# Optimization experiments

Hardware: AMD Instinct MI355X
Metric: run time of the kernel (lower is better)

Reference implementation:

```python
"""Hybrid decoder trunk: 4 layers of parallel head groups (Hymba-style).

Each layer: pre-RMSNorm -> ONE combined input projection whose columns are
partitioned between a multi-head latent attention (MLA) head group and a
stick-breaking attention head group (each with its own SiLU gate path) ->
per-group output RMSNorm * SiLU(gate) -> concatenation over head groups ->
ONE output projection -> residual add. 16 learned meta tokens are prepended
before layer 0 and dropped after the final RMSNorm.

Inputs:  x (BATCH, SEQ, D_MODEL) float32 plus per-layer weights stacked on a
         leading DEPTH axis.
Output:  (BATCH, SEQ, D_MODEL)
"""
import math
import jax, jax.numpy as jnp
from jax import lax
import numpy as np

D_MODEL = 4096
BATCH = 4
SEQ = 4096
DEPTH = 4

N_META = 16
D_MIX = D_MODEL
MLA_HEADS = D_MODEL // 256
MLA_NOPE = 128
MLA_ROPE = 64
MLA_V = 128
Q_LORA = D_MODEL // 4
KV_LORA = D_MODEL // 8
SB_HEADS = D_MODEL // 256
SB_HEAD_DIM = 128
W_MLA = MLA_HEADS * MLA_V
W_SB = SB_HEADS * SB_HEAD_DIM
BLOCK_Q = 128
ROPE_THETA = 10000.0
EPS = 1e-6
MLA_SCALE = 1.0 / math.sqrt(MLA_NOPE + MLA_ROPE)
SB_SCALE = 1.0 / math.sqrt(SB_HEAD_DIM)
IN_SIZES = (Q_LORA, KV_LORA, MLA_ROPE, W_MLA, W_SB, W_SB, W_SB, W_SB)
D_IN = Q_LORA + KV_LORA + MLA_ROPE + W_MLA + 4 * W_SB


def rms_norm(x, g):
    xf = x.astype(jnp.float32)
    y = xf * lax.rsqrt(jnp.mean(xf * xf, axis=-1, keepdims=True) + EPS)
    return (y * g.astype(jnp.float32)).astype(x.dtype)


def rope_tables(pos, dtype):
    inv_freq = ROPE_THETA ** (-jnp.arange(0, MLA_ROPE, 2, dtype=jnp.float32) / MLA_ROPE)
    ang = pos.astype(jnp.float32)[:, None] * inv_freq[None, :]
    return jnp.cos(ang).astype(dtype), jnp.sin(ang).astype(dtype)


def apply_rope(x, cos, sin):
    half = x.shape[-1] // 2
    x1, x2 = x[..., :half], x[..., half:]
    return jnp.concatenate([x1 * cos - x2 * sin, x2 * cos + x1 * sin], axis=-1)


def mla_block(q_nope, q_rope, k_nope, k_rope, v, q_pos, k_pos):
    s = (jnp.einsum('bqhd,bkhd->bhqk', q_nope, k_nope, preferred_element_type=jnp.float32)
         + jnp.einsum('bqhr,bkr->bhqk', q_rope, k_rope, preferred_element_type=jnp.float32))
    s = s * MLA_SCALE
    causal = k_pos[None, :] <= q_pos[:, None]
    s = jnp.where(causal, s, -jnp.inf)
    p = jax.nn.softmax(s, axis=-1)
    return jnp.einsum('bhqk,bkhd->bqhd', p.astype(v.dtype), v)


def sb_block(q, k, v, q_pos, k_pos):
    z = jnp.einsum('bqhd,bkhd->bhqk', q, k, preferred_element_type=jnp.float32) * SB_SCALE
    strict = k_pos[None, :] < q_pos[:, None]
    log_beta = jax.nn.log_sigmoid(z)
    log_one_minus = jnp.where(strict, jax.nn.log_sigmoid(-z), 0.0)
    log_remaining = lax.cumsum(log_one_minus, axis=3, reverse=True) - log_one_minus
    a = jnp.where(strict, jnp.exp(log_beta + log_remaining), 0.0)
    return jnp.einsum('bhqk,bkhd->bqhd', a.astype(v.dtype), v)


def blocked_attention(block_fn, qs, kvs, pos):
    """Sweep queries in blocks: the meta tokens form their own leading block of
    N_META queries (keys = meta tokens only); the real tokens follow in blocks
    of BLOCK_Q queries against all keys with a causal mask."""
    B, L = qs[0].shape[0], qs[0].shape[1]
    meta_out = block_fn(*[a[:, :N_META] for a in qs], *[a[:, :N_META] for a in kvs],
                        pos[:N_META], pos[:N_META])
    n_blk = (L - N_META) // BLOCK_Q

    def to_blocks(a):
        r = a[:, N_META:].reshape((B, n_blk, BLOCK_Q) + a.shape[2:])
        return jnp.moveaxis(r, 1, 0)

    q_blocks = tuple(to_blocks(a) for a in qs)
    pos_blocks = pos[N_META:].reshape(n_blk, BLOCK_Q)

    def body(args):
        *qb, pb = args
        return block_fn(*qb, *kvs, pb, pos)

    out = lax.map(body, (*q_blocks, pos_blocks))
    out = jnp.moveaxis(out, 0, 1).reshape((B, L - N_META) + out.shape[3:])
    return jnp.concatenate([meta_out, out], axis=1)


def hybrid_layer(h, g_norm, w_in, g_q, g_kv, w_uq, w_ukv, g_out_mla, g_out_sb, w_o,
                 cos, sin, pos):
    B, L, _ = h.shape
    u = rms_norm(h, g_norm)
    proj = u @ w_in
    split_points = tuple(int(v) for v in np.cumsum(IN_SIZES)[:-1])
    c_q, c_kv, k_r, z_mla, q_sb, k_sb, v_sb, z_sb = jnp.split(proj, split_points, axis=-1)

    q = (rms_norm(c_q, g_q) @ w_uq).reshape(B, L, MLA_HEADS, MLA_NOPE + MLA_ROPE)
    q_nope = q[..., :MLA_NOPE]
    q_rope = apply_rope(q[..., MLA_NOPE:], cos[:, None, :], sin[:, None, :])
    kv = (rms_norm(c_kv, g_kv) @ w_ukv).reshape(B, L, MLA_HEADS, MLA_NOPE + MLA_V)
    k_nope, v_mla = kv[..., :MLA_NOPE], kv[..., MLA_NOPE:]
    k_rope = apply_rope(k_r, cos, sin)
    y_mla = blocked_attention(mla_block, (q_nope, q_rope), (k_nope, k_rope, v_mla), pos)
    y_mla = y_mla.reshape(B, L, W_MLA)

    q_s = q_sb.reshape(B, L, SB_HEADS, SB_HEAD_DIM)
    k_s = k_sb.reshape(B, L, SB_HEADS, SB_HEAD_DIM)
    v_s = v_sb.reshape(B, L, SB_HEADS, SB_HEAD_DIM)
    y_sb = blocked_attention(sb_block, (q_s,), (k_s, v_s), pos).reshape(B, L, W_SB)

    y = jnp.concatenate([rms_norm(y_mla, g_out_mla) * jax.nn.silu(z_mla),
                         rms_norm(y_sb, g_out_sb) * jax.nn.silu(z_sb)], axis=-1)
    return h + y @ w_o


def setup_inputs(seed: int = 0) -> dict:
    key = jax.random.key(seed)
    ks = jax.random.split(key, 13)
    f32 = jnp.float32
    x = jax.random.normal(ks[0], (BATCH, SEQ, D_MODEL), f32)
    meta_tokens = jax.random.normal(ks[1], (N_META, D_MODEL), f32)
    g_norm = 1.0 + 0.02 * jax.random.normal(ks[2], (DEPTH, D_MODEL), f32)
    w_in = jax.random.normal(ks[3], (DEPTH, D_MODEL, D_IN), f32) * D_MODEL ** -0.5
    g_q = 1.0 + 0.02 * jax.random.normal(ks[4], (DEPTH, Q_LORA), f32)
    g_kv = 1.0 + 0.02 * jax.random.normal(ks[5], (DEPTH, KV_LORA), f32)
    w_uq = jax.random.normal(ks[6], (DEPTH, Q_LORA, MLA_HEADS * (MLA_NOPE + MLA_ROPE)), f32) * Q_LORA ** -0.5
    w_ukv = jax.random.normal(ks[7], (DEPTH, KV_LORA, MLA_HEADS * (MLA_NOPE + MLA_V)), f32) * KV_LORA ** -0.5
    g_out_mla = 1.0 + 0.02 * jax.random.normal(ks[8], (DEPTH, W_MLA), f32)
    g_out_sb = 1.0 + 0.02 * jax.random.normal(ks[9], (DEPTH, W_SB), f32)
    w_o = jax.random.normal(ks[10], (DEPTH, D_MIX, D_MODEL), f32) * D_MIX ** -0.5
    g_final = 1.0 + 0.02 * jax.random.normal(ks[11], (D_MODEL,), f32)
    return {"x": x, "meta_tokens": meta_tokens, "g_norm": g_norm, "w_in": w_in,
            "g_q": g_q, "g_kv": g_kv, "w_uq": w_uq, "w_ukv": w_ukv,
            "g_out_mla": g_out_mla, "g_out_sb": g_out_sb, "w_o": w_o,
            "g_final": g_final}


def reference(x, meta_tokens, g_norm, w_in, g_q, g_kv, w_uq, w_ukv, g_out_mla, g_out_sb,
              w_o, g_final):
    B = x.shape[0]
    meta = jnp.broadcast_to(meta_tokens[None].astype(x.dtype), (B, N_META, D_MODEL))
    h = jnp.concatenate([meta, x], axis=1)
    L = h.shape[1]
    pos = jnp.arange(L, dtype=jnp.int32)
    cos, sin = rope_tables(pos, x.dtype)
    for i in range(DEPTH):
        h = hybrid_layer(h, g_norm[i], w_in[i], g_q[i], g_kv[i], w_uq[i], w_ukv[i],
                         g_out_mla[i], g_out_sb[i], w_o[i], cos, sin, pos)
    return rms_norm(h[:, N_META:], g_final)
```

## Files before the change

kernel.hip:

```cpp
#include <hip/hip_runtime.h>
#include <hip/hip_bf16.h>
#include <cstdio>
#include <cstdint>
#include <cmath>
namespace pg8 {
#define PG8_LAS __attribute__((address_space(3)))
typedef unsigned short bf16_t;
typedef short bf16x8 __attribute__((ext_vector_type(8)));
typedef float f32x4 __attribute__((ext_vector_type(4)));
typedef unsigned u32x4 __attribute__((ext_vector_type(4)));
constexpr int BM = 256, BK = 64, HALF = 128, HTB = HALF * BK * 2  , STAGE_BYTES = 8 * HTB, NXCD = 8, WGM = 8;

__host__ __device__ __forceinline__ int lds_byte(int r, int c) { const int st = (r >> 4) * 2 + (c >> 5), rr = r & 15, cc = c & 31, ob = rr * 64 + cc * 2; return st * 1024 + (ob ^ (((ob >> 9) & 1) << 5)); }
__host__ __device__ __forceinline__ void stage_rc(int b, int& R, int& C) { const int st = b / 1024, sb = b % 1024, swz = sb ^ (((sb >> 9) & 1) << 5); R = (st >> 1) * 16 + swz / 64; C = (st & 1) * 32 + (swz % 64) / 2; }
__host__ __device__ __forceinline__ int perm32(int rho) { const int n = rho >> 4, i = rho & 15; return 8 * (i >> 2) + 4 * n + (i & 3); }

struct Unit { int pm, pn, koff; };
struct Gemm { const bf16_t* A; const bf16_t* Bt; int M, N, K, ld; };

struct StaticOrder {
    int nM, nN, nwg, G, c;
    __host__ __device__ void init(int M, int N, int G_, int c_) { nM = M / BM; nN = N / BM; nwg = nM * nN; G = G_; c = c_; }
    __host__ __device__ __forceinline__ bool next(int i, Unit& u) const {
        const long L = (long)i * G + c; if (L >= nwg) return false;
        int wgid = (int)L; { const int q = nwg / NXCD, r = nwg % NXCD, xcd = wgid % NXCD, off = wgid / NXCD; wgid = (xcd < r ? xcd * (q + 1) : r * (q + 1) + (xcd - r) * q) + off; }
        const int nig = WGM * nN, gid = wgid / nig, fm = gid * WGM, gsz = (nM - fm) < WGM ? (nM - fm) : WGM;
        u.pm = fm + ((wgid % nig) % gsz); u.pn = (wgid % nig) / gsz; u.koff = 0; return true;
    }
    __device__ __forceinline__ void a_ready(const Unit&) const {}
    __device__ __forceinline__ void done(const Unit&) const {}
};
struct InAOrder {
    int G, c;
    __host__ __device__ __forceinline__ bool next(int i, Unit& u) const {
        const int L = i * G + c; if (L >= 512) return false;
        const int x = L & 7, j = L >> 3;
        if (x < 7) { u.pm = 8 * x + (j & 7); u.pn = j >> 3; }
        else if (j < 54) { u.pm = 56 + j % 9; u.pn = j / 9; }
        else { const int jj = j - 54; u.pm = 56 + jj % 5; u.pn = 6 + jj / 5; }
        u.koff = 0; return true;
    }
    __device__ __forceinline__ void a_ready(const Unit&) const {}
    __device__ __forceinline__ void done(const Unit&) const {}
};
struct InBOrder {
    int G, c;
    __host__ __device__ __forceinline__ bool next(int i, Unit& u) const {
        constexpr int nM = 65, nN = 39, nwg = nM * nN;
        const int L = i * G + c; if (L >= nwg + 8) return false;
        u.koff = 0;
        if (L >= nwg) { const int k = L - nwg; u.pm = 61 + (k & 3); u.pn = 6 + (k >> 2); return true; }
        int wgid = L; { constexpr int q = nwg / NXCD, r = nwg % NXCD; const int xcd = wgid % NXCD, off = wgid / NXCD; wgid = (xcd < r ? xcd * (q + 1) : r * (q + 1) + (xcd - r) * q) + off; }
        constexpr int nig = WGM * nN; const int gid = wgid / nig, fm = gid * WGM, gsz = (nM - fm) < WGM ? (nM - fm) : WGM;
        u.pm = fm + ((wgid % nig) % gsz); u.pn = 8 + (wgid % nig) / gsz; return true;
    }
    __device__ __forceinline__ void a_ready(const Unit&) const {}
    __device__ __forceinline__ void done(const Unit&) const {}
};
struct SplitKOrder {
    int pm, nN, nS, kslice, G, c;
    __host__ __device__ __forceinline__ bool next(int i, Unit& u) const { const int L = i * G + c; if (L >= nN * nS) return false; u.pm = pm; u.pn = L % nN; u.koff = (L / nN) * kslice; return true; }
    __device__ __forceinline__ void a_ready(const Unit&) const {}
    __device__ __forceinline__ void done(const Unit&) const {}
};

__device__ __forceinline__ unsigned cvt_pk_bf16(float lo, float hi) { unsigned r; asm volatile("v_cvt_pk_bf16_f32 %0, %1, %2" : "=v"(r) : "v"(lo), "v"(hi)); return r; }
typedef float f32x2 __attribute__((ext_vector_type(2)));

constexpr int SEQL = 4112;
__device__ __forceinline__ void st8_bf16(bf16_t* p, f32x4 v0, f32x4 v1) {
    u32x4 w; w.x = cvt_pk_bf16(v0[0], v0[1]); w.y = cvt_pk_bf16(v0[2], v0[3]); w.z = cvt_pk_bf16(v1[0], v1[1]); w.w = cvt_pk_bf16(v1[2], v1[3]);
    *(u32x4*)p = w;
}
__device__ __forceinline__ float bf_lo(unsigned w) { return __builtin_bit_cast(float, w << 16); }
__device__ __forceinline__ float bf_hi(unsigned w) { return __builtin_bit_cast(float, w & 0xffff0000u); }
__device__ __forceinline__ float st8_bf16_ss(bf16_t* p, f32x4 v0, f32x4 v1) {
    u32x4 w; w.x = cvt_pk_bf16(v0[0], v0[1]); w.y = cvt_pk_bf16(v0[2], v0[3]); w.z = cvt_pk_bf16(v1[0], v1[1]); w.w = cvt_pk_bf16(v1[2], v1[3]);
    *(u32x4*)p = w; float ss = 0.f;
#pragma unroll
    for (int e = 0; e < 4; ++e) { const float x = bf_lo(w[e]), y = bf_hi(w[e]); ss += x * x + y * y; }
    return ss;
}
__device__ __forceinline__ void rope8(const float* tab, f32x4 x1a, f32x4 x1b, f32x4 x2a, f32x4 x2b, bf16_t* o1, bf16_t* o2) {
    const f32x4 c0 = *(const f32x4*)tab, c1 = *(const f32x4*)(tab + 4), s0 = *(const f32x4*)(tab + 32), s1 = *(const f32x4*)(tab + 36);
    st8_bf16(o1, x1a * c0 - x2a * s0, x1b * c1 - x2b * s1);
    st8_bf16(o2, x2a * c0 + x1a * s0, x2b * c1 + x1b * s1);
}
struct EpiIn {
    static constexpr bool PERM = true, AFTER_DRAIN = false, MID = false, PRE = true;
    bf16_t* CQN; bf16_t* CKVN; float* SSQQ; float* SSQKV; bf16_t* KR; bf16_t* Z; bf16_t* QSB; bf16_t* KSB; bf16_t* VSB; const float* rope; const float* rstd;
    __device__ __forceinline__ void pre(float (&p)[4], const Unit& u, int wr, int wc, int fr, int fq) const {
        const int row = u.pm * BM + wr * 64 + fr + (fq >> 1) * HALF + (fq & 1) * 32;
        p[0] = rstd[row]; p[1] = rstd[row + 16];
    }
    __device__ __forceinline__ void epi(const f32x4 (&acc)[2][2][4][2], const Unit& u, int wr, int wc, int fr, int fq, const float (&p)[4]) const {
        const int pn = u.pn, row0 = u.pm * BM + wr * 64 + fr, cin = wc * 32 + 8 * fq;
        float rs[2][4];
#pragma unroll
        for (int ai = 0; ai < 2; ++ai)
#pragma unroll
            for (int m = 0; m < 4; ++m) rs[ai][m] = __shfl(p[m & 1], fr + 16 * (2 * ai + (m >> 1)));
        if (pn < 6) {
            bf16_t* base; float* sq; int ldc, col, nsl, sl;
            if (pn < 4) { base = CQN; ldc = 1024; col = pn * 256; sq = SSQQ; nsl = 16; sl = 4 * pn + wc; } else { base = CKVN; ldc = 512; col = (pn - 4) * 256; sq = SSQKV; nsl = 8; sl = 4 * (pn - 4) + wc; }
#pragma unroll
            for (int ai = 0; ai < 2; ++ai)
#pragma unroll
                for (int m = 0; m < 4; ++m) { const int row = row0 + ai * HALF + m * 16; bf16_t* rowp = base + (size_t)row * ldc + col + cin; float ss = 0.f;
#pragma unroll
                    for (int bj = 0; bj < 2; ++bj) ss += st8_bf16_ss(rowp + bj * HALF, acc[ai][bj][m][0] * rs[ai][m], acc[ai][bj][m][1] * rs[ai][m]);
                    ss += __shfl_xor(ss, 16); ss += __shfl_xor(ss, 32);
                    if (fq == 0) sq[(size_t)row * nsl + sl] = ss; }
        } else if (pn == 6) {
            if (wc == 0) {
#pragma unroll
                for (int ai = 0; ai < 2; ++ai)
#pragma unroll
                    for (int m = 0; m < 4; ++m) { const int row = row0 + ai * HALF + m * 16, pos = row % SEQL;
                        bf16_t* o = KR + (size_t)row * 64 + 8 * fq;
                        rope8(rope + pos * 64 + 8 * fq, acc[ai][0][m][0] * rs[ai][m], acc[ai][0][m][1] * rs[ai][m], acc[ai][1][m][0] * rs[ai][m], acc[ai][1][m][1] * rs[ai][m], o, o + 32); }
            }
        } else {
            bf16_t* base; int ldc, col; float qs = 1.f;
            if (pn < 15) { base = Z; ldc = 4096; col = (pn - 7) * 256; }
            else if (pn < 23) { base = QSB; ldc = 2048; col = (pn - 15) * 256; qs = -0.12751743f; }
            else if (pn < 31) { base = KSB; ldc = 2048; col = (pn - 23) * 256; }
            else if (pn < 39) { base = VSB; ldc = 2048; col = (pn - 31) * 256; }
            else { base = Z; ldc = 4096; col = 2048 + (pn - 39) * 256; }
#pragma unroll
            for (int ai = 0; ai < 2; ++ai)
#pragma unroll
                for (int m = 0; m < 4; ++m) { bf16_t* rowp = base + (size_t)(row0 + ai * HALF + m * 16) * ldc + col + cin;
#pragma unroll
                    for (int bj = 0; bj < 2; ++bj) st8_bf16(rowp + bj * HALF, acc[ai][bj][m][0] * (rs[ai][m] * qs), acc[ai][bj][m][1] * (rs[ai][m] * qs)); }
        }
    }
};
struct EpiUq {
    static constexpr bool PERM = true, AFTER_DRAIN = false, MID = false, PRE = true;
    bf16_t* QM; const float* rope; const float* SSQQ;
    __device__ __forceinline__ void pre(float (&p)[4], const Unit& u, int wr, int wc, int fr, int fq) const {
        const int row = u.pm * BM + wr * 64 + fr + (fq >> 1) * HALF + (fq & 1) * 32;
#pragma unroll
        for (int j = 0; j < 2; ++j) { const f32x4* sp = (const f32x4*)(SSQQ + (size_t)(row + 16 * j) * 16); const f32x4 a = sp[0], b = sp[1], c = sp[2], d = sp[3];
            const float s = ((a[0] + a[1]) + (a[2] + a[3])) + ((b[0] + b[1]) + (b[2] + b[3])) + ((c[0] + c[1]) + (c[2] + c[3])) + ((d[0] + d[1]) + (d[2] + d[3]));
            p[j] = 1.0f / sqrtf(s * (1.0f / 1024.0f) + 1e-6f); }
    }
    __device__ __forceinline__ void epi(const f32x4 (&acc)[2][2][4][2], const Unit& u, int wr, int wc, int fr, int fq, const float (&p)[4]) const {
        const int pn = u.pn, row0 = u.pm * BM + wr * 64 + fr, cin = wc * 32 + 8 * fq;
#define RSQ_(ai, m) (__shfl(p[(m) & 1], fr + 16 * (2 * (ai) + ((m) >> 1))) * 0.10411754f)
        if (pn < 8) {
#pragma unroll
            for (int ai = 0; ai < 2; ++ai)
#pragma unroll
                for (int m = 0; m < 4; ++m) { bf16_t* rowp = QM + (size_t)(row0 + ai * HALF + m * 16) * 3072 + cin; const float r_ = RSQ_(ai, m);
#pragma unroll
                    for (int bj = 0; bj < 2; ++bj) st8_bf16(rowp + (2 * pn + bj) * 192, acc[ai][bj][m][0] * r_, acc[ai][bj][m][1] * r_); }
        } else {
            const int head = 4 * (pn - 8) + wc;
#pragma unroll
            for (int ai = 0; ai < 2; ++ai)
#pragma unroll
                for (int m = 0; m < 4; ++m) { const int row = row0 + ai * HALF + m * 16, pos = row % SEQL; const float r_ = RSQ_(ai, m);
                    bf16_t* o = QM + (size_t)row * 3072 + head * 192 + 128 + 8 * fq;
                    rope8(rope + pos * 64 + 8 * fq, acc[ai][0][m][0] * r_, acc[ai][0][m][1] * r_, acc[ai][1][m][0] * r_, acc[ai][1][m][1] * r_, o, o + 32); }
        }
#undef RSQ_
    }
};
struct EpiUkv {
    static constexpr bool PERM = true, AFTER_DRAIN = false, MID = false, PRE = true;
    bf16_t* KM; bf16_t* VM; const float* SSQKV;
    __device__ __forceinline__ void pre(float (&p)[4], const Unit& u, int wr, int wc, int fr, int fq) const {
        const int row = u.pm * BM + wr * 64 + fr + (fq >> 1) * HALF + (fq & 1) * 32;
#pragma unroll
        for (int j = 0; j < 2; ++j) { const f32x4* sp = (const f32x4*)(SSQKV + (size_t)(row + 16 * j) * 8); const f32x4 a = sp[0], b = sp[1];
            const float s = ((a[0] + a[1]) + (a[2] + a[3])) + ((b[0] + b[1]) + (b[2] + b[3]));
            p[j] = 1.0f / sqrtf(s * (1.0f / 512.0f) + 1e-6f); }
    }
    __device__ __forceinline__ void epi(const f32x4 (&acc)[2][2][4][2], const Unit& u, int wr, int wc, int fr, int fq, const float (&p)[4]) const {
        const int pn = u.pn, row0 = u.pm * BM + wr * 64 + fr, cin = wc * 32 + 8 * fq;

        bf16_t* base = pn < 8 ? KM : VM; const int col = (pn & 7) * 256;
#pragma unroll
        for (int ai = 0; ai < 2; ++ai)
#pragma unroll
            for (int m = 0; m < 4; ++m) { bf16_t* rowp = base + (size_t)(row0 + ai * HALF + m * 16) * 2048 + col + cin;
                const float r_ = __shfl(p[m & 1], fr + 16 * (2 * ai + (m >> 1)));
#pragma unroll
                for (int bj = 0; bj < 2; ++bj) st8_bf16(rowp + bj * HALF, acc[ai][bj][m][0] * r_, acc[ai][bj][m][1] * r_); }
    }
};
struct EpiResBf {
    static constexpr bool PERM = true, AFTER_DRAIN = false, MID = true, PRE = false;
    bf16_t* HB; float* SSQ; const PG8_LAS float* tab;
    __device__ __forceinline__ void mid(f32x4 (&acc)[2][2][4][2], const Unit& u, int wr, int wc, int fr, int fq) const {
        const int row0 = wr * 64 + fr; float f[2][4];
#pragma unroll
        for (int ai = 0; ai < 2; ++ai)
#pragma unroll
            for (int m = 0; m < 4; ++m) f[ai][m] = tab[row0 + ai * HALF + m * 16];
#pragma unroll
        for (int ai = 0; ai < 2; ++ai)
#pragma unroll
            for (int bj = 0; bj < 2; ++bj)
#pragma unroll
                for (int m = 0; m < 4; ++m)
// ... 688 lines not shown
    }
}
template <int MODE>
__device__ __forceinline__ void h_rows(Frame& F, const float* x, const float* meta, bf16* HB, const float* slab, const float* SSQ, float* RSTD, const float* g, float* out) {
    const int gw = F.vcu * NWAVES + F.wave, NGW = F.G * NWAVES; int lane = F.lane; asm volatile("" : "+v"(lane));
    if (MODE == 0) {
        for (int row = gw; row < MP; row += NGW) {
            if (row >= M) { GAS v4u* hw = (GAS v4u*)(HB + (size_t)row * DM) + lane;
#pragma unroll
                for (int j = 0; j < 8; ++j) hw[64 * j] = (v4u){0u, 0u, 0u, 0u};
                if (lane == 0) RSTD[row] = 0.f;
                continue; }
            const int b = row / SEQL, t = row % SEQL;
            h_row<0>(t < NMETA ? meta + (size_t)t * DM : x + ((size_t)b * SEQ + (t - NMETA)) * DM, HB, row, false, nullptr, RSTD, nullptr, nullptr, lane);
        }
    } else {
        for (int i4 = F.vcu; i4 < (M - MFULL) * 4; i4 += F.G) if ((i4 & 3) == 0) {
            const int row = MFULL + (i4 >> 2), col = 512 * F.wave + 8 * lane;
            const v4u hv = *(const GAS v4u*)(HB + (size_t)row * DM + col);
            f32x4 a0 = (f32x4){bflo(hv.x), bfhi(hv.x), bflo(hv.y), bfhi(hv.y)}, a1 = (f32x4){bflo(hv.z), bfhi(hv.z), bflo(hv.w), bfhi(hv.w)};
            f32x4 s0[16], s1[16];
#pragma unroll
            for (int s = 0; s < 16; ++s) { const GAS f32x4* pr = (const GAS f32x4*)(slab + ((size_t)s * 64 + (row - MFULL)) * DM + col); s0[s] = pr[0]; s1[s] = pr[1]; }
#pragma unroll
            for (int s = 0; s < 16; ++s) { a0 += s0[s]; a1 += s1[s]; }
            float ss;
            if (MODE == 1) { v4u w; w.x = pk2(a0.x, a0.y); w.y = pk2(a0.z, a0.w); w.z = pk2(a1.x, a1.y); w.w = pk2(a1.z, a1.w);
                *(GAS v4u*)(HB + (size_t)row * DM + col) = w; ss = 0.f;
#pragma unroll
                for (int e = 0; e < 4; ++e) { const float p = bflo(w[e]), q = bfhi(w[e]); ss += p * p + q * q; } }
            else ss = (a0.x * a0.x + a0.y * a0.y) + (a0.z * a0.z + a0.w * a0.w) + (a1.x * a1.x + a1.y * a1.y) + (a1.z * a1.z + a1.w * a1.w);
            ss = wave_sum(ss);
            LAS float* red = (LAS float*)(F.lds + RING_OFF);
            if (lane == 0) red[F.wave] = ss;
            __syncthreads();
            float tot = 0.f;
#pragma unroll
            for (int w = 0; w < NWAVES; ++w) tot += red[w];
            const float rstd = 1.0f / sqrtf(tot * (1.0f / DM) + EPS);
            if (MODE == 1) { if (F.wave == 0 && lane == 0) RSTD[row] = rstd; }
            else { const int b = row / SEQL, t = row % SEQL; GAS f32x4* orow = (GAS f32x4*)(out + ((size_t)b * SEQ + (t - NMETA)) * DM + col); const GAS f32x4* gr = (const GAS f32x4*)(g + col);
                orow[0] = (a0 * rstd) * gr[0]; orow[1] = (a1 * rstd) * gr[1]; }
            __syncthreads();
        }
        if (MODE == 1) {
            for (int r4 = gw * 4; r4 < MFULL; r4 += NGW * 4) { const int row = r4 + (lane >> 4);
                const f32x4 v = *(const GAS f32x4*)(SSQ + (size_t)row * 64 + (lane & 15) * 4); float s = (v.x + v.y) + (v.z + v.w);
                s += __shfl_xor(s, 1); s += __shfl_xor(s, 2); s += __shfl_xor(s, 4); s += __shfl_xor(s, 8);
                if ((lane & 15) == 0) RSTD[row] = 1.0f / sqrtf(s * (1.0f / DM) + EPS); }
        } else {
            for (int row = gw; row < MFULL; row += NGW) { if (row % SEQL < NMETA) continue; h_row<2>(nullptr, HB, row, false, slab, RSTD, g, out, lane); }
        }
    }
}
__device__ __forceinline__ void p0_prologue(Frame& F, const float* const* in, unsigned char* ws) {
    LAS float* scr = (LAS float*)(F.lds + RING_OFF + F.wave * 16384);
    const int gw = F.vcu * NWAVES + F.wave, NGW = F.G * NWAVES;
    const float *w_in = in[3], *w_uq = in[6], *w_ukv = in[7], *w_o = in[10];
    bf16* Win_t = (bf16*)(ws + WS_WIN); bf16* Wuq_t = (bf16*)(ws + WS_WUQ); bf16* Wukv_t = (bf16*)(ws + WS_WUKV); bf16* Wo_t = (bf16*)(ws + WS_WO);
    constexpr int C_IN = 64 * 370, C_UQ = 16 * 96, C_UKV = 8 * 128, C_WO = 64 * 128, C_L = C_IN + C_UQ + C_UKV + C_WO;
    for (int it = gw; it < DEPTH * C_L; it += NGW) {
        const int l = it / C_L; int r = it % C_L;
        if (r < C_IN) { const int kb = r / 370, sb = r % 370, src = 32 * sb; const int dst = src < 1536 ? src : (src == 1536 ? 1536 : (src == 1568 ? 1664 : src + 192));
            transpose_item(w_in + (size_t)l * DM * DIN, DIN, DM, Win_t + (size_t)l * NIN * DM, src, dst, 64 * kb, scr, F.lane, in[2] + (size_t)l * DM); continue; }
        r -= C_IN;
        if (r < C_UQ) { const int kb = r / 96, sb = r % 96, hd = sb / 6, jb = sb % 6; const int dst = jb < 4 ? hd * 128 + jb * 32 : (8 + hd / 4) * 256 + (jb - 4) * 128 + (hd % 4) * 32;
            transpose_item(w_uq + (size_t)l * QL * NUQ, NUQ, QL, Wuq_t + (size_t)l * NUQ * QL, 32 * sb, dst, 64 * kb, scr, F.lane, in[4] + (size_t)l * QL); continue; }
        r -= C_UQ;
        if (r < C_UKV) { const int kb = r / 128, sb = r % 128, hd = sb / 8, jb = sb % 8; const int dst = jb < 4 ? hd * 128 + jb * 32 : 2048 + hd * 128 + (jb - 4) * 32;
            transpose_item(w_ukv + (size_t)l * KVL * NUKV, NUKV, KVL, Wukv_t + (size_t)l * NUKV * KVL, 32 * sb, dst, 64 * kb, scr, F.lane, in[5] + (size_t)l * KVL); continue; }
        r -= C_UKV;
        { const int kb = r / 128, sb = r % 128; transpose_item(w_o + (size_t)l * DM * DM, DM, DM, Wo_t + (size_t)l * DM * DM, 32 * sb, 32 * sb, 64 * kb, scr, F.lane, kb < 32 ? in[8] + (size_t)l * 2048 : in[9] + (size_t)l * 2048 - 2048); }
    }
    const int gtid = F.vcu * (NWAVES * 64) + F.tid, NT = F.G * NWAVES * 64;
    for (int idx = gtid; idx < DEPTH * 192 * 512; idx += NT) {
        const int l = idx / (192 * 512), r = idx % (192 * 512), row = r / 512, c16 = r % 512, drow = row < 96 ? 1568 + row : 1696 + (row - 96);
        *(GAS v4u*)(Win_t + ((size_t)l * NIN + drow) * DM + c16 * 8) = (v4u){0u, 0u, 0u, 0u}; }
    for (int idx = gtid; idx < (MP - M) * 512; idx += NT) *(GAS v4u*)((bf16*)(ws + WS_A) + (size_t)M * 4096 + (size_t)idx * 8) = (v4u){0u, 0u, 0u, 0u};
    float* rope = (float*)(ws + WS_ROPE);
    for (int idx = gtid; idx < SEQL * 32; idx += NT) { const int pos = idx >> 5, i = idx & 31;
        const float inv = powf(10000.0f, -(float)(2 * i) / 64.0f), ang = (float)pos * inv;
        rope[pos * 64 + i] = cosf(ang); rope[pos * 64 + 32 + i] = sinf(ang); }
    h_rows<0>(F, in[0], in[1], (bf16*)(ws + WS_U), nullptr, nullptr, (float*)(ws + WS_RSTD), nullptr, nullptr);
}

struct Args { const float* in[12]; float* out; unsigned char* ws; int ph_lo, ph_hi; };
constexpr int NPH = 1 + 7 * DEPTH;
__global__ void __launch_bounds__(NWAVES * 64, 2) hymba_fwd(Args args) {
    extern __shared__ __attribute__((aligned(16))) unsigned char lds[];
    Frame F;
    F.lds = (LAS unsigned char*)lds;
    F.MISC = (volatile LAS unsigned*)(F.lds + MISC_OFF);
    F.tid = threadIdx.x; F.lane = F.tid & 63; F.wave = __builtin_amdgcn_readfirstlane(F.tid >> 6);
    F.G = gridDim.x; { const int bx = blockIdx.x; F.vcu = (F.G % 8 == 0) ? (bx % 8) * (F.G / 8) + bx / 8 : bx; }
    unsigned char* ws = args.ws;
    F.ctl = (gu32*)(ws + WS_CTL);
    for (int u = F.tid; u < (LDS_BYTES - LDSCTL_OFF) / 4; u += NWAVES * 64) ((LAS unsigned*)(F.lds + LDSCTL_OFF))[u] = 0u;
    __syncthreads();
    XcdBarrier bar; bar.bar = (unsigned*)(F.ctl + CW_BAR); bar.x = 0; bar.st = nullptr;
    if (!MK_MULTI) bar = xcd_barrier_post((unsigned*)(F.ctl + CW_BAR), F.MISC + 8);
    const int lo = args.ph_lo, hi = args.ph_hi;
#ifndef PHMASK
#define PHMASK 0x1ff
#endif
#define EN(t) (((PHMASK) >> (t)) & 1)
#define IN(k) (lo <= (k) && (k) < hi)
#ifndef REP_BAR
#define REP_BAR 1
#endif
#define GRID_BAR(k) do { if (IN((k) + 1)) { if (!MK_MULTI) for (int rb_ = 0; rb_ < REP_BAR; ++rb_) xcd_barrier(bar); } } while (0)
#define WSL_() GAS unsigned char* wsl = (GAS unsigned char*)ws; asm volatile("" : "+s"(wsl))
#define U ((bf16*)(wsl + WS_U))
#define SSQ ((float*)(wsl + WS_SSQ))
#define RSTD ((float*)(wsl + WS_RSTD))
#define SSQY ((float*)(wsl + WS_SSQY))
#define RATIO ((float*)(wsl + WS_RATIO))
#define RSB ((float*)(wsl + WS_RSB))
#define SSQQ ((float*)(wsl + WS_SSQQ))
#define SSQKV ((float*)(wsl + WS_SSQKV))
#define CQN ((bf16*)(wsl + WS_CQN))
#define CKVN ((bf16*)(wsl + WS_CKVN))
#define KR ((bf16*)(wsl + WS_KR))
#define Zb ((bf16*)(wsl + WS_Z))
#define QSB ((bf16*)(wsl + WS_QSB))
#define KSB ((bf16*)(wsl + WS_KSB))
#define VSB ((bf16*)(wsl + WS_VSB))
#define QM ((bf16*)(wsl + WS_QM))
#define KM ((bf16*)(wsl + WS_KM))
#define VM ((bf16*)(wsl + WS_VM))
#define A ((bf16*)(wsl + WS_A))
#define rope ((const float*)(wsl + WS_ROPE))

    #ifndef REP_THIN
#define REP_THIN 1
#endif
    if (EN(0) && IN(0)) { for (int rep = 0; rep < REP_THIN; ++rep) p0_prologue(F, args.in, ws); GRID_BAR(0); }
    for (int l = 0; l < DEPTH; ++l) {
        const int pb = 1 + 7 * l;
        if (EN(1) && IN(pb)) {
            WSL_();
            pg8::Gemm g{U, (const bf16*)(wsl + WS_WIN) + (size_t)l * NIN * DM, MP, NIN, DM}; pg8::InAOrder S{F.G, (int)blockIdx.x};
            pg8::EpiIn E{CQN, CKVN, SSQQ, SSQKV, KR, Zb, QSB, KSB, VSB, rope, RSTD};
            pg8::gemm_phase<pg8::EpiIn, pg8::InAOrder, true, true>(F.lds + RING_OFF, g, S, E);
            GRID_BAR(pb);
        }
        if (EN(3) && IN(pb + 2)) {
            WSL_();
            { pg8::Gemm g{U, (const bf16*)(wsl + WS_WIN) + (size_t)l * NIN * DM, MP, NIN, DM}; pg8::InBOrder S{F.G, (int)blockIdx.x};
              pg8::EpiIn E{CQN, CKVN, SSQQ, SSQKV, KR, Zb, QSB, KSB, VSB, rope, RSTD};
              pg8::gemm_phase<pg8::EpiIn, pg8::InBOrder, true, true>(F.lds + RING_OFF, g, S, E); }
            { pg8::Gemm g{CQN, (const bf16*)(wsl + WS_WUQ) + (size_t)l * NUQ * QL, MP, NUQ, QL}; pg8::StaticOrder S; S.init(MP, NUQ, F.G, (int)(F.G - 1 - blockIdx.x));
              pg8::EpiUq E{QM, rope, SSQQ};
              pg8::gemm_phase<pg8::EpiUq, pg8::StaticOrder, true, true>(F.lds + RING_OFF, g, S, E); }
            { pg8::Gemm g{CKVN, (const bf16*)(wsl + WS_WUKV) + (size_t)l * NUKV * KVL, MP, NUKV, KVL}; pg8::StaticOrder S; S.init(MP, NUKV, F.G, (int)(F.G - 1 - blockIdx.x));
              pg8::EpiUkv E{KM, VM, SSQKV};
              pg8::gemm_phase<pg8::EpiUkv, pg8::StaticOrder, true, true>(F.lds + RING_OFF, g, S, E); }
            GRID_BAR(pb + 2);
        }
        if (IN(pb + 3)) {
            WSL_(); char* al = (char*)lds + RING_OFF;
            const int npair = (512 - F.vcu + F.G - 1) / F.G;
            const int m0a = F.vcu, m0b = (F.vcu + F.G - 64 % F.G) % F.G;
            const int nmeta_a = m0a < 64 ? (63 - m0a) / F.G + 1 : 0, nmeta_b = m0b < 64 ? (63 - m0b) / F.G + 1 : 0;
#ifndef REP_MLA
#define REP_MLA 1
#endif
            if (EN(4)) for (int rep = 0; rep < REP_MLA; ++rep) {
#pragma clang loop unroll(disable)
                for (int j = 0; j < 2 * npair + nmeta_a; ++j) {
                    int bh, qb;
                    if (j < 2 * npair) { const int item = F.vcu + F.G * (j >> 1), p = item & 7; bh = item >> 3; qb = (j & 1) ? 1 + p : 16 - p; }
                    else { bh = m0a + F.G * (j - 2 * npair); qb = 0; }
                    const size_t row0 = (size_t)(bh >> 4) * SEQL; const int hd = bh & 15;
                    att::mla_block(QM + row0 * 3072 + hd * 192, KM + row0 * 2048 + hd * 128, KR + row0 * 64, VM + row0 * 2048 + hd * 128, A + row0 * 4096 + hd * 128, Zb + row0 * 4096 + hd * 128, SSQY + row0 * 32 + hd, qb, al);
                }
            }
#ifndef REP_SB
#define REP_SB 1
#endif
            if (EN(5)) {
#pragma clang loop unroll(disable)
                for (int j = 0; ; ++j) {
                    int item = F.vcu + F.G * j; bool meta = false;
                    if (item >= 1024) { const int nreg = (1024 - F.vcu + F.G - 1) / F.G;
                        const int m = (F.vcu + F.G - 64 % F.G) % F.G + F.G * (j - nreg); if (m >= 32) break; item = m; meta = true; }
                    const int bhA = meta ? 2 * item : item >> 4, bhB = meta ? 2 * item + 1 : bhA, hbA = meta ? 0 : 2 * (item & 15) + 1, hbB = meta ? 0 : hbA + 1;
                    const size_t rA = (size_t)(bhA >> 4) * SEQL, rB = (size_t)(bhB >> 4) * SEQL; const int hA = bhA & 15, hB = bhB & 15;
                    const att::SbHalf HA{QSB + rA * 2048 + hA * 128, KSB + rA * 2048 + hA * 128, VSB + rA * 2048 + hA * 128, Zb + rA * 4096 + 2048 + hA * 128, A + rA * 4096 + 2048 + hA * 128, SSQY + rA * 32 + 16 + hA, hbA};
                    const att::SbHalf HB{QSB + rB * 2048 + hB * 128, KSB + rB * 2048 + hB * 128, VSB + rB * 2048 + hB * 128, Zb + rB * 4096 + 2048 + hB * 128, A + rB * 4096 + 2048 + hB * 128, SSQY + rB * 32 + 16 + hB, hbB};
                    att::sb_block2(HA, HB, al);
                }
            }
            GRID_BAR(pb + 3);
        }
        if (EN(7) && IN(pb + 5)) {
            WSL_();
            LAS float* ytab = (LAS float*)(F.lds + LDSCTL_OFF + 1024);
#define FILL_YTAB(pm_) do { int t0_ = F.tid; asm volatile("" : "+v"(t0_)); for (int r_ = t0_; r_ < 256; r_ += NWAVES * 64) { const int row_ = (pm_) * 256 + r_; float ra_ = 0.f, rb_ = 0.f;                                  \
                if (row_ < M) { const GAS f32x4* sp_ = (const GAS f32x4*)(SSQY + (size_t)row_ * 32); float s1_ = 0.f, s2_ = 0.f;                                                  \
                    _Pragma("unroll") for (int j_ = 0; j_ < 4; ++j_) { const f32x4 a_ = sp_[j_], b_ = sp_[4 + j_]; s1_ += (a_.x + a_.y) + (a_.z + a_.w); s2_ += (b_.x + b_.y) + (b_.z + b_.w); } \
                    const float r1_ = 1.0f / sqrtf(s1_ * (1.0f / 2048) + EPS), r2_ = 1.0f / sqrtf(s2_ * (1.0f / 2048) + EPS); ra_ = r1_ / r2_; rb_ = r2_; }                     \
                ytab[r_] = ra_; ytab[256 + r_] = rb_; } __syncthreads(); } while (0)
            { pg8::Gemm g{A, (const bf16*)(wsl + WS_WO) + (size_t)l * DM * DM, 16384, DM, DM, DM}; pg8::StaticOrder S; S.init(16384, DM, F.G, (int)blockIdx.x);
              { pg8::Unit u0; if (S.next(0, u0)) FILL_YTAB(u0.pm); else __syncthreads(); }
              pg8::EpiResBf E{U, SSQ, (const LAS float*)ytab};
              pg8::gemm_phase<pg8::EpiResBf, pg8::StaticOrder, true, true>(F.lds + RING_OFF, g, S, E); }
#if defined(REP_OUT)
#endif
            { pg8::Gemm g{A, (const bf16*)(wsl + WS_WO) + (size_t)l * DM * DM, MP, DM, 256, DM}; pg8::SplitKOrder S{64, 16, 16, 256, F.G, (int)blockIdx.x};
              FILL_YTAB(64);
              pg8::EpiSlab E{(float*)(wsl + WS_SLAB), 256, (const LAS float*)ytab};
              pg8::gemm_phase<pg8::EpiSlab, pg8::SplitKOrder, true, true>(F.lds + RING_OFF, g, S, E); }
#undef FILL_YTAB
            GRID_BAR(pb + 5);
        }
        if (EN(8) && IN(pb + 6)) {
            WSL_();
            if (l + 1 < DEPTH) { h_rows<1>(F, nullptr, nullptr, U, (const float*)(wsl + WS_SLAB), SSQ, RSTD, nullptr, nullptr); GRID_BAR(pb + 6); }
            else h_rows<2>(F, nullptr, nullptr, U, (const float*)(wsl + WS_SLAB), SSQ, RSTD, args.in[11], args.out);
        }
    }
#undef IN
#undef GRID_BAR
#undef WSL_
#undef U
#undef SSQ
#undef RSTD
#undef SSQY
#undef RATIO
#undef RSB
#undef SSQQ
#undef SSQKV
#undef CQN
#undef CKVN
#undef KR
#undef Zb
#undef QSB
#undef KSB
#undef VSB
#undef QM
#undef KM
#undef VM
#undef A
#undef rope
}

extern "C" void kernel_launch(void* const* d_in, const int* in_sizes, int n_in, void* d_out, int out_size, void* d_ws, size_t ws_size, hipStream_t stream) {
    static int grid = 0;
    if (grid == 0) {
        if (n_in != 12 || in_sizes[0] != BATCH * SEQ * DM || out_size != BATCH * SEQ * DM || ws_size < WS_END) {
            fprintf(stderr, "kernel_launch: shape/workspace mismatch (n_in %d, in0 %d, out %d, ws %zu, need %zu); nothing launched\n", n_in, n_in > 0 ? in_sizes[0] : -1, out_size, ws_size, (size_t)WS_END); grid = -1; return; }
        int dev = 0, cus = 0, per_cu = 0;
        if (hipGetDevice(&dev) != hipSuccess || hipDeviceGetAttribute(&cus, hipDeviceAttributeMultiprocessorCount, dev) != hipSuccess) { grid = -1; return; }
        if (hipFuncSetAttribute((const void*)hymba_fwd, hipFuncAttributeMaxDynamicSharedMemorySize, LDS_BYTES) != hipSuccess) { fprintf(stderr, "kernel_launch: hipFuncSetAttribute failed\n"); grid = -1; return; }
        if (hipOccupancyMaxActiveBlocksPerMultiprocessor(&per_cu, (const void*)hymba_fwd, NWAVES * 64, LDS_BYTES) != hipSuccess || per_cu < 1)
            fprintf(stderr, "kernel_launch: note: occupancy query reports %d workgroups per CU\n", per_cu);
        (void)hipGetLastError();
        grid = cus;
    }
    if (grid < 0) return;
    if (hipMemsetAsync((char*)d_ws + WS_CTL, 0, CTL_ZERO_BYTES, stream) != hipSuccess) return;
    Args a{};
    for (int i = 0; i < 12; ++i) a.in[i] = (const float*)d_in[i];
    a.out = (float*)d_out; a.ws = (unsigned char*)d_ws;
#if MK_MULTI
    for (int ph = 0; ph < NPH; ++ph) { a.ph_lo = ph; a.ph_hi = ph + 1; hipLaunchKernelGGL(hymba_fwd, dim3(grid), dim3(NWAVES * 64), LDS_BYTES, stream, a); }
#else
    a.ph_lo = 0; a.ph_hi = NPH;
    hipLaunchKernelGGL(hymba_fwd, dim3(grid), dim3(NWAVES * 64), LDS_BYTES, stream, a);
#endif
    const hipError_t le = hipPeekAtLastError();
    if (le != hipSuccess) fprintf(stderr, "kernel_launch: launch failed: %s\n", hipGetErrorName(le));
}
```

Baseline: 10.32 ms.

## Use atomic-counter dynamic work scheduling for UKV GEMM and stick-breaking attention

Adds a DynOrder scheduler: after a fixed number of statically assigned tiles, each workgroup takes its next tile from a global atomic counter. This replaces static round-robin for the up-KV projection GEMM. The stick-breaking attention loop also switches to dynamic scheduling, issuing the next-item fetch asynchronously before the current block runs. Items are reordered so the longest causal pairs come first. The goal is better load balance across uneven work, at the cost of per-item atomics and barriers, and it relies on the counters being zeroed in the workspace.

```diff
diff --git a/kernel.hip b/kernel.hip
--- a/kernel.hip
+++ b/kernel.hip
@@ -53,6 +53,24 @@
         int wgid = L; { constexpr int q = nwg / NXCD, r = nwg % NXCD; const int xcd = wgid % NXCD, off = wgid / NXCD; wgid = (xcd < r ? xcd * (q + 1) : r * (q + 1) + (xcd - r) * q) + off; }
         constexpr int nig = WGM * nN; const int gid = wgid / nig, fm = gid * WGM, gsz = (nM - fm) < WGM ? (nM - fm) : WGM;
         u.pm = fm + ((wgid % nig) % gsz); u.pn = 8 + (wgid % nig) / gsz; return true;
+    }
+    __device__ __forceinline__ void a_ready(const Unit&) const {}
+    __device__ __forceinline__ void done(const Unit&) const {}
+};
+struct DynOrder {
+    __attribute__((address_space(1))) unsigned* ctr; volatile PG8_LAS unsigned* slot; int nM, nN, nwg, nstat, G, c;
+    __device__ __forceinline__ bool next(int i, Unit& u) const {
+        int L;
+        if (i < nstat) L = i * G + c;
+        else {
+            int t_ = threadIdx.x; asm volatile("" : "+v"(t_));
+            if (t_ == 0) { const unsigned v = __hip_atomic_fetch_add(ctr, 1u, __ATOMIC_RELAXED, __HIP_MEMORY_SCOPE_AGENT); slot[i & 1] = (unsigned)(nstat * G) + v; }
+            asm volatile("s_waitcnt lgkmcnt(0)" ::: "memory"); __builtin_amdgcn_s_barrier(); asm volatile("" ::: "memory");
+            L = __builtin_amdgcn_readfirstlane((int)slot[i & 1]);
+        }
+        if (L >= nwg) return false;
+        const int nig = WGM * nN, gid = L / nig, fm = gid * WGM, gsz = (nM - fm) < WGM ? (nM - fm) : WGM;
+        u.pm = fm + ((L % nig) % gsz); u.pn = (L % nig) / gsz; u.koff = 0; return true;
     }
     __device__ __forceinline__ void a_ready(const Unit&) const {}
     __device__ __forceinline__ void done(const Unit&) const {}
@@ -1047,9 +1065,10 @@
             { pg8::Gemm g{CQN, (const bf16*)(wsl + WS_WUQ) + (size_t)l * NUQ * QL, MP, NUQ, QL}; pg8::StaticOrder S; S.init(MP, NUQ, F.G, (int)(F.G - 1 - blockIdx.x));
               pg8::EpiUq E{QM, rope, SSQQ};
               pg8::gemm_phase<pg8::EpiUq, pg8::StaticOrder, true, true>(F.lds + RING_OFF, g, S, E); }
-            { pg8::Gemm g{CKVN, (const bf16*)(wsl + WS_WUKV) + (size_t)l * NUKV * KVL, MP, NUKV, KVL}; pg8::StaticOrder S; S.init(MP, NUKV, F.G, (int)(F.G - 1 - blockIdx.x));
+            { pg8::Gemm g{CKVN, (const bf16*)(wsl + WS_WUKV) + (size_t)l * NUKV * KVL, MP, NUKV, KVL};
+              pg8::DynOrder S{(GAS unsigned*)(wsl + WS_CTL) + 64 + 16 * l, (volatile LAS unsigned*)(F.lds + LDSCTL_OFF + 4096), MP / 256, NUKV / 256, (MP / 256) * (NUKV / 256), 2, F.G, (int)blockIdx.x};
               pg8::EpiUkv E{KM, VM, SSQKV};
-              pg8::gemm_phase<pg8::EpiUkv, pg8::StaticOrder, true, true>(F.lds + RING_OFF, g, S, E); }
+              pg8::gemm_phase<pg8::EpiUkv, pg8::DynOrder, true, true>(F.lds + RING_OFF, g, S, E); }
             GRID_BAR(pb + 2);
         }
         if (IN(pb + 3)) {
@@ -1074,16 +1093,30 @@
 #define REP_SB 1
 #endif
             if (EN(5)) {
+                const int dyn0 = 2 * F.G < 1024 ? 2 * F.G : 1024; int js = 0, nextdyn = 0;
+                volatile LAS unsigned* slot = (volatile LAS unsigned*)(F.lds + LDSCTL_OFF + 4096 + 64);
+                GAS unsigned* sbctr = (GAS unsigned*)(wsl + WS_CTL) + 2048 + 32 * l;
+                int t0_ = threadIdx.x; asm volatile("" : "+v"(t0_)); const int w0_ = __builtin_amdgcn_readfirstlane(t0_ >> 6);
+                if (!(F.vcu < dyn0)) {
+                    if (t0_ == 0) slot[0] = __hip_atomic_fetch_add(sbctr, 1u, __ATOMIC_RELAXED, __HIP_MEMORY_SCOPE_AGENT);
+                    __syncthreads(); nextdyn = __builtin_amdgcn_readfirstlane((int)slot[0]); }
 #pragma clang loop unroll(disable)
-                for (int j = 0; ; ++j) {
-                    int item = F.vcu + F.G * j; bool meta = false;
-                    if (item >= 1024) { const int nreg = (1024 - F.vcu + F.G - 1) / F.G;
-                        const int m = (F.vcu + F.G - 64 % F.G) % F.G + F.G * (j - nreg); if (m >= 32) break; item = m; meta = true; }
-                    const int bhA = meta ? 2 * item : item >> 4, bhB = meta ? 2 * item + 1 : bhA, hbA = meta ? 0 : 2 * (item & 15) + 1, hbB = meta ? 0 : hbA + 1;
+                for (;;) {
+                    int item;
+                    if (js < 2 && F.vcu + F.G * js < dyn0) { item = F.vcu + F.G * js; ++js; }
+                    else { js = 2; item = dyn0 + nextdyn; if (item >= 1024 + 32) break; }
+                    const bool ndyn = !(js < 2 && F.vcu + F.G * js < dyn0);
+                    unsigned pend_ = 0;
+                    if (ndyn && w0_ == 0) asm volatile("s_mov_b64 exec, 1\n\tglobal_atomic_add %0, %1, %2, off sc0\n\ts_mov_b64 exec, -1" : "=v"(pend_) : "v"(sbctr), "v"(1u) : "memory");
+                    const bool meta = item >= 1024; if (meta) item -= 1024;
+                    const int ppq = 15 - (item >> 6);
+                    const int bhA = meta ? 2 * item : item & 63, bhB = meta ? 2 * item + 1 : bhA, hbA = meta ? 0 : 2 * ppq + 1, hbB = meta ? 0 : hbA + 1;
                     const size_t rA = (size_t)(bhA >> 4) * SEQL, rB = (size_t)(bhB >> 4) * SEQL; const int hA = bhA & 15, hB = bhB & 15;
                     const att::SbHalf HA{QSB + rA * 2048 + hA * 128, KSB + rA * 2048 + hA * 128, VSB + rA * 2048 + hA * 128, Zb + rA * 4096 + 2048 + hA * 128, A + rA * 4096 + 2048 + hA * 128, SSQY + rA * 32 + 16 + hA, hbA};
                     const att::SbHalf HB{QSB + rB * 2048 + hB * 128, KSB + rB * 2048 + hB * 128, VSB + rB * 2048 + hB * 128, Zb + rB * 4096 + 2048 + hB * 128, A + rB * 4096 + 2048 + hB * 128, SSQY + rB * 32 + 16 + hB, hbB};
                     att::sb_block2(HA, HB, al);
+                    if (ndyn) { if (w0_ == 0) { asm volatile("s_waitcnt vmcnt(0)" ::: "memory"); if (t0_ == 0) slot[0] = pend_; }
+                        __syncthreads(); nextdyn = __builtin_amdgcn_readfirstlane((int)slot[0]); }
                 }
             }
             GRID_BAR(pb + 3);
```

New measurement: 10.26 ms (median of 2 runs). No clear change (-0.6%).
